# Kernel tuning notes

Hardware: AMD Instinct MI355X
Metric: run time of the kernel (lower is better)

The kernel has to match this reference:

```python
"""Hybrid bidirectional encoder trunk (Hymba-style parallel head groups), post-norm with DeepNorm.

Each layer:
  h      = x @ w_in                      single combined projection, columns split among
                                         [attn q | attn k | attn v | sgu u | sgu v]
  attn   = windowed GQA (|t-s| <= 128) with ALiBi distance penalty and per-head sink logit
  sgu    = chunked spatial gating unit: gelu -> u * (W_s @ LN(v) + b) over 128-position chunks
  x      = LayerNorm(alpha * x + concat(attn, sgu) @ w_o)
  x      = LayerNorm(alpha * x + SwiGLU(x))
Inputs : x_prompt (BATCH, SEQ, D_MODEL), x_sample (DEC_BATCH, DEC_SEQ, D_MODEL), weights stacked over DEPTH.
Outputs: (y_prompt (BATCH, SEQ, D_MODEL), y_sample (DEC_BATCH, DEC_SEQ, D_MODEL)).
"""
import math
import jax, jax.numpy as jnp
from jax import lax
import numpy as np

D_MODEL = 2048
BATCH = 8
SEQ = 2048
DEPTH = 1
DEC_BATCH = 4
DEC_SEQ = 2048

HEAD_DIM = 128
N_HEADS = 8
N_KV_HEADS = 2
ATTN_WIDTH = N_HEADS * HEAD_DIM
KV_WIDTH = N_KV_HEADS * HEAD_DIM
N_SGU_GROUPS = 8
SGU_GROUP_DIM = 128
SGU_WIDTH = N_SGU_GROUPS * SGU_GROUP_DIM
MIX_WIDTH = ATTN_WIDTH + SGU_WIDTH
IN_WIDTH = ATTN_WIDTH + 2 * KV_WIDTH + 2 * SGU_WIDTH
BLOCK = 128
WINDOW = 128
D_FF = int(math.ceil(8 * D_MODEL / 3 / 256) * 256)
LN_EPS = 1e-5
NEG_INF = -1e30
DEEPNORM_ALPHA = (2.0 * DEPTH) ** 0.25
DEEPNORM_BETA = (8.0 * DEPTH) ** -0.25


def _layer_norm(x, g, b):
    xf = x.astype(jnp.float32)
    mu = jnp.mean(xf, axis=-1, keepdims=True)
    xc = xf - mu
    var = jnp.mean(xc * xc, axis=-1, keepdims=True)
    y = xc * lax.rsqrt(var + LN_EPS) * g.astype(jnp.float32) + b.astype(jnp.float32)
    return y.astype(x.dtype)


def _alibi_slopes():
    h = np.arange(1, N_HEADS + 1, dtype=np.float32)
    return jnp.asarray(2.0 ** (-8.0 * h / N_HEADS), dtype=jnp.float32)


def _window_attention(q, k, v, sink):
    B, S, H, D = q.shape
    Hkv = k.shape[2]
    G = H // Hkv
    NC = S // BLOCK
    qb = q.reshape(B, NC, BLOCK, Hkv, G, D)
    pad = ((0, 0), (BLOCK, BLOCK), (0, 0), (0, 0))
    kp = jnp.pad(k, pad).reshape(B, NC + 2, BLOCK, Hkv, D)
    vp = jnp.pad(v, pad).reshape(B, NC + 2, BLOCK, Hkv, D)
    kb = jnp.concatenate([kp[:, :-2], kp[:, 1:-1], kp[:, 2:]], axis=2)
    vb = jnp.concatenate([vp[:, :-2], vp[:, 1:-1], vp[:, 2:]], axis=2)
    scale = 1.0 / math.sqrt(D)
    s = jnp.einsum('bcqhgd,bckhd->bchgqk', qb, kb,
                   preferred_element_type=jnp.float32) * scale
    rel = jnp.arange(3 * BLOCK)[None, :] - BLOCK - jnp.arange(BLOCK)[:, None]
    dist = jnp.abs(rel)
    kpos = jnp.arange(NC)[:, None] * BLOCK - BLOCK + jnp.arange(3 * BLOCK)[None, :]
    valid = (dist <= WINDOW)[None] & ((kpos >= 0) & (kpos < S))[:, None, :]
    slopes = _alibi_slopes().reshape(Hkv, G)
    s = s - slopes[:, :, None, None] * dist.astype(jnp.float32)
    s = jnp.where(valid[None, :, None, None], s, NEG_INF)
    sk = sink.astype(jnp.float32).reshape(Hkv, G)[None, None, :, :, None]
    m = jnp.maximum(jnp.max(s, axis=-1), sk)
    p = jnp.exp(s - m[..., None])
    den = jnp.sum(p, axis=-1) + jnp.exp(sk - m)
    w = (p / den[..., None]).astype(v.dtype)
    o = jnp.einsum('bchgqk,bckhd->bcqhgd', w, vb)
    return o.reshape(B, S, H * D)


def _chunk_sgu(z, ln_g, ln_b, w_s, b_s):
    B, S, _ = z.shape
    NC = S // BLOCK
    u, gv = z[..., :SGU_WIDTH], z[..., SGU_WIDTH:]
    gv = _layer_norm(gv, ln_g, ln_b)
    gv = gv.reshape(B, NC, BLOCK, N_SGU_GROUPS, SGU_GROUP_DIM)
    mixed = jnp.einsum('gts,bcsgd->bctgd', w_s.astype(gv.dtype), gv) + b_s.T[:, :, None].astype(gv.dtype)
    return u * mixed.reshape(B, S, SGU_WIDTH)


def _layer(x, w_in, ln_sgu_g, ln_sgu_b, w_s, b_s, attn_sink, w_o,
           ln1_g, ln1_b, w_gate, w_up, w_down, ln2_g, ln2_b):
    B, S, _ = x.shape
    h = x @ w_in
    o0 = ATTN_WIDTH
    o1 = o0 + KV_WIDTH
    o2 = o1 + KV_WIDTH
    q = h[..., :o0].reshape(B, S, N_HEADS, HEAD_DIM)
    k = h[..., o0:o1].reshape(B, S, N_KV_HEADS, HEAD_DIM)
    v = h[..., o1:o2].reshape(B, S, N_KV_HEADS, HEAD_DIM)
    attn = _window_attention(q, k, v, attn_sink)
    sgu = _chunk_sgu(jax.nn.gelu(h[..., o2:]), ln_sgu_g, ln_sgu_b, w_s, b_s)
    mix = jnp.concatenate([attn, sgu], axis=-1) @ w_o
    x = _layer_norm(DEEPNORM_ALPHA * x + mix, ln1_g, ln1_b)
    ff = (jax.nn.silu(x @ w_gate) * (x @ w_up)) @ w_down
    x = _layer_norm(DEEPNORM_ALPHA * x + ff, ln2_g, ln2_b)
    return x


def setup_inputs(seed: int = 0) -> dict:
    key = jax.random.key(seed)
    ks = jax.random.split(key, 16)
    f32 = jnp.float32
    nrm = lambda k, shape, s: jax.random.normal(k, shape, f32) * s
    return {
        "x_prompt": jax.random.normal(ks[0], (BATCH, SEQ, D_MODEL), f32),
        "x_sample": jax.random.normal(ks[1], (DEC_BATCH, DEC_SEQ, D_MODEL), f32),
        "w_in": nrm(ks[2], (DEPTH, D_MODEL, IN_WIDTH), D_MODEL ** -0.5),
        "ln_sgu_g": 1.0 + nrm(ks[3], (DEPTH, SGU_WIDTH), 0.01),
        "ln_sgu_b": nrm(ks[4], (DEPTH, SGU_WIDTH), 0.01),
        "w_s": nrm(ks[5], (DEPTH, N_SGU_GROUPS, BLOCK, BLOCK), BLOCK ** -0.5),
        "b_s": 1.0 + nrm(ks[6], (DEPTH, N_SGU_GROUPS, BLOCK), 0.01),
        "attn_sink": nrm(ks[7], (DEPTH, N_HEADS), 0.5),
        "w_o": nrm(ks[8], (DEPTH, MIX_WIDTH, D_MODEL), MIX_WIDTH ** -0.5 * DEEPNORM_BETA),
        "ln1_g": 1.0 + nrm(ks[9], (DEPTH, D_MODEL), 0.01),
        "ln1_b": nrm(ks[10], (DEPTH, D_MODEL), 0.01),
        "w_gate": nrm(ks[11], (DEPTH, D_MODEL, D_FF), D_MODEL ** -0.5),
        "w_up": nrm(ks[12], (DEPTH, D_MODEL, D_FF), D_MODEL ** -0.5),
        "w_down": nrm(ks[13], (DEPTH, D_FF, D_MODEL), D_FF ** -0.5 * DEEPNORM_BETA),
        "ln2_g": 1.0 + nrm(ks[14], (DEPTH, D_MODEL), 0.01),
        "ln2_b": nrm(ks[15], (DEPTH, D_MODEL), 0.01),
    }


def reference(x_prompt, x_sample, w_in, ln_sgu_g, ln_sgu_b, w_s, b_s, attn_sink, w_o,
              ln1_g, ln1_b, w_gate, w_up, w_down, ln2_g, ln2_b):
    y_prompt = x_prompt
    y_sample = x_sample
    for l in range(DEPTH):
        p = (w_in[l], ln_sgu_g[l], ln_sgu_b[l], w_s[l], b_s[l], attn_sink[l], w_o[l],
             ln1_g[l], ln1_b[l], w_gate[l], w_up[l], w_down[l], ln2_g[l], ln2_b[l])
        y_prompt = _layer(y_prompt, *p)
        y_sample = _layer(y_sample, *p)
    return (y_prompt, y_sample)
```

## Files before the change

### kernel.hip

```cpp
#include <hip/hip_runtime.h>
#include <hip/hip_cooperative_groups.h>
#include <cstdio>
#include <cstdint>
namespace cg = cooperative_groups;

namespace pg8 {
#define PG8_LAS __attribute__((address_space(3)))
typedef unsigned short bf16_t;
typedef short bf16x8 __attribute__((ext_vector_type(8)));
typedef float f32x4 __attribute__((ext_vector_type(4)));
typedef unsigned u32x4 __attribute__((ext_vector_type(4)));
constexpr int BM = 256, BK = 64, HALF = 128, HTB = HALF * BK * 2  , STAGE_BYTES = 8 * HTB, NXCD = 8, WGM = 8;

__host__ __device__ __forceinline__ int lds_byte(int r, int c) { const int st = (r >> 4) * 2 + (c >> 5), rr = r & 15, cc = c & 31, ob = rr * 64 + cc * 2; return st * 1024 + (ob ^ (((ob >> 9) & 1) << 5)); }
__host__ __device__ __forceinline__ void stage_rc(int b, int& R, int& C) { const int st = b / 1024, sb = b % 1024, swz = sb ^ (((sb >> 9) & 1) << 5); R = (st >> 1) * 16 + swz / 64; C = (st & 1) * 32 + (swz % 64) / 2; }
__host__ __device__ __forceinline__ int perm32(int rho) { const int n = rho >> 4, i = rho & 15; return 8 * (i >> 2) + 4 * n + (i & 3); }

struct Unit { int pm, pn; };
struct Gemm { const bf16_t* A; const bf16_t* Bt; int M, N, K; };

struct StaticOrder {
    int nM, nN, nwg, G, c;
    __host__ __device__ void init(int M, int N, int G_, int c_) { nM = M / BM; nN = N / BM; nwg = nM * nN; G = G_; c = c_; }
    __host__ __device__ bool next(int i, Unit& u) const {
        const long L = (long)i * G + c; if (L >= nwg) return false;
        int wgid = (int)L; { const int q = nwg / NXCD, r = nwg % NXCD, xcd = wgid % NXCD, off = wgid / NXCD; wgid = (xcd < r ? xcd * (q + 1) : r * (q + 1) + (xcd - r) * q) + off; }
        const int nig = WGM * nN, gid = wgid / nig, fm = gid * WGM, gsz = (nM - fm) < WGM ? (nM - fm) : WGM;
        u.pm = fm + ((wgid % nig) % gsz); u.pn = (wgid % nig) / gsz; return true;
    }
    __device__ __forceinline__ void a_ready(const Unit&) const {}
    __device__ __forceinline__ void done(const Unit&) const {}
};

__device__ __forceinline__ unsigned cvt_pk_bf16(float lo, float hi) { unsigned r; asm("v_cvt_pk_bf16_f32 %0, %1, %2" : "=v"(r) : "v"(lo), "v"(hi)); return r; }

template <class Epi, class Sched, bool ALIGN_EPI = false, bool SP2 = false>
__device__ __forceinline__ void gemm_phase(PG8_LAS unsigned char* lds, const Gemm g, const Sched& S, const Epi& E) {
    int tid_ = threadIdx.x; asm volatile("" : "+v"(tid_));
    const int tid = tid_, wid = __builtin_amdgcn_readfirstlane(tid >> 6), lane = tid & 63, wr = wid >> 2, wc = wid & 3, fr = lane & 15, fq = lane >> 4;
    const int K = g.K, nt = K / BK;
    unsigned voffA[2], voffB[2];
#pragma unroll
    for (int i = 0; i < 2; ++i) { int R, C; stage_rc(tid * 16 + i * 8192, R, C); const int Rb = Epi::PERM ? ((R & ~31) + perm32(R & 31)) : R;
        voffA[i] = (unsigned)(R * K + C) * 2u; voffB[i] = (unsigned)(Rb * K + C) * 2u; }
    const size_t kstep = (size_t)(BK * 2);
    const size_t hstep = (size_t)HALF * K * 2;
    const size_t tstep = 2 * hstep;
    const unsigned ldsw = (unsigned)wid * 1024u;
    const int aoff = lds_byte(wr * 64 + fr, fq * 8), boff = lds_byte(wc * 32 + fr, fq * 8);
#define PG8_SA(b, h) (((b) * 2 + (h)) * HTB)
#define PG8_SB(b, h) ((4 + (b) * 2 + (h)) * HTB)
#define PG8_STAGE(bufoff, gbase, voff) do { _Pragma("unroll") for (int _i = 0; _i < 2; ++_i) \
        __builtin_amdgcn_global_load_lds((const unsigned*)((const char*)(gbase) + (voff)[_i]), (PG8_LAS unsigned*)(lds + (bufoff) + ldsw + _i * 8192), 16, 0, 0); } while (0)
#define PG8_LDA(dst, b, h) do { _Pragma("unroll") for (int m = 0; m < 4; ++m) _Pragma("unroll") for (int k = 0; k < 2; ++k) dst[m][k] = *(const PG8_LAS bf16x8*)(lds + PG8_SA(b, h) + aoff + m * 2048 + k * 1024); } while (0)
#define PG8_LDB(dst, b, h) do { _Pragma("unroll") for (int n = 0; n < 2; ++n) _Pragma("unroll") for (int k = 0; k < 2; ++k) dst[n][k] = *(const PG8_LAS bf16x8*)(lds + PG8_SB(b, h) + boff + n * 2048 + k * 1024); } while (0)
#define PG8_MMA(ai, bj, At, Bt) do { __builtin_amdgcn_s_setprio(1); _Pragma("unroll") for (int m = 0; m < 4; ++m) _Pragma("unroll") for (int n = 0; n < 2; ++n) _Pragma("unroll") for (int k = 0; k < 2; ++k) \
        acc[ai][bj][m][n] = __builtin_amdgcn_mfma_f32_16x16x32_bf16(Bt[n][k], At[m][k], acc[ai][bj][m][n], 0, 0, 0); __builtin_amdgcn_s_setprio(0); } while (0)
#define PG8_WAIT_V(n) asm volatile("s_waitcnt vmcnt(" #n ")" ::: "memory")
#define PG8_WAIT_L(n) asm volatile("s_waitcnt lgkmcnt(" #n ")" ::: "memory")
#define PG8_BAR __builtin_amdgcn_s_barrier()
#define PG8_SCHED __builtin_amdgcn_sched_barrier(0)
    Unit cur, nxt; int ui = 0;
    if (!S.next(0, cur)) return;
    f32x4 acc[2][2][4][2];
#pragma unroll
    for (int a = 0; a < 2; ++a)
#pragma unroll
        for (int b = 0; b < 2; ++b)
#pragma unroll
            for (int m = 0; m < 4; ++m)
#pragma unroll
                for (int n = 0; n < 2; ++n) acc[a][b][m][n] = (f32x4){0.f, 0.f, 0.f, 0.f};
    bf16x8 At[4][2], B0[2][2], B1[2][2];
    const char* cA = (const char*)g.A + (size_t)cur.pm * tstep; const char* cB = (const char*)g.Bt + (size_t)cur.pn * tstep;
    S.a_ready(cur);
    if constexpr (SP2) {
        PG8_STAGE(PG8_SB(0, 0), cB, voffB); PG8_STAGE(PG8_SB(0, 1), cB + hstep, voffB); PG8_STAGE(PG8_SA(0, 0), cA, voffA); PG8_STAGE(PG8_SA(0, 1), cA + hstep, voffA);
        if (wr == 1) PG8_BAR;
        PG8_WAIT_V(2); PG8_BAR;
        PG8_STAGE(PG8_SB(1, 0), cB + kstep, voffB); PG8_STAGE(PG8_SA(1, 0), cA + kstep, voffA); PG8_STAGE(PG8_SB(1, 1), cB + hstep + kstep, voffB);
        PG8_WAIT_V(6); PG8_BAR;
    } else {
        PG8_STAGE(PG8_SB(0, 0), cB, voffB); PG8_STAGE(PG8_SA(0, 0), cA, voffA); PG8_STAGE(PG8_SB(0, 1), cB + hstep, voffB); PG8_STAGE(PG8_SA(0, 1), cA + hstep, voffA);
        if (wr == 1) PG8_BAR;
        PG8_WAIT_V(4); PG8_BAR;
        PG8_STAGE(PG8_SB(1, 0), cB + kstep, voffB); PG8_STAGE(PG8_SA(1, 0), cA + kstep, voffA); PG8_STAGE(PG8_SB(1, 1), cB + hstep + kstep, voffB);
        PG8_WAIT_V(6); PG8_BAR;
    }
    for (;;) {
        const bool has_next = S.next(ui + 1, nxt);
        const char* nA = has_next ? (const char*)g.A + (size_t)nxt.pm * tstep : cA; const char* nB = has_next ? (const char*)g.Bt + (size_t)nxt.pn * tstep : cB;
        for (int t = 0; t < nt; t += 2) {
            const bool last = (t == nt - 2);
            const char* a1 = cA + (size_t)(t + 1) * kstep;
            const char* a2 = last ? nA : cA + (size_t)(t + 2) * kstep; const char* b2 = last ? nB : cB + (size_t)(t + 2) * kstep;
            const char* a3 = a2 + kstep; const char* b3 = b2 + kstep;
            if (last && has_next) S.a_ready(nxt);
            if constexpr (SP2) {
            PG8_LDB(B0, 0, 0); PG8_LDB(B1, 0, 1); PG8_SCHED; PG8_LDA(At, 0, 0); PG8_STAGE(PG8_SA(1, 1), a1 + hstep, voffA);
            PG8_WAIT_V(8); PG8_WAIT_L(0); PG8_BAR; PG8_MMA(0, 0, At, B0); PG8_MMA(0, 1, At, B1); PG8_BAR; PG8_SCHED;
            PG8_LDA(At, 0, 1); PG8_STAGE(PG8_SB(0, 0), b2, voffB); PG8_STAGE(PG8_SB(0, 1), b2 + hstep, voffB); PG8_STAGE(PG8_SA(0, 0), a2, voffA);
            PG8_WAIT_V(8); PG8_WAIT_L(0); PG8_BAR; PG8_MMA(1, 0, At, B0); PG8_MMA(1, 1, At, B1); PG8_BAR; PG8_SCHED;
            PG8_LDB(B0, 1, 0); PG8_LDB(B1, 1, 1); PG8_SCHED; PG8_LDA(At, 1, 0); PG8_STAGE(PG8_SA(0, 1), a2 + hstep, voffA);
            PG8_WAIT_V(8); PG8_WAIT_L(0); PG8_BAR; PG8_MMA(0, 0, At, B0); PG8_MMA(0, 1, At, B1); PG8_BAR; PG8_SCHED;
            PG8_LDA(At, 1, 1); PG8_STAGE(PG8_SB(1, 0), b3, voffB); PG8_STAGE(PG8_SB(1, 1), b3 + hstep, voffB); PG8_STAGE(PG8_SA(1, 0), a3, voffA);
            PG8_WAIT_V(8); PG8_WAIT_L(0); PG8_BAR; PG8_MMA(1, 0, At, B0); PG8_MMA(1, 1, At, B1); PG8_BAR; PG8_SCHED;
            } else {
            PG8_LDB(B0, 0, 0); PG8_SCHED; PG8_LDA(At, 0, 0); PG8_STAGE(PG8_SA(1, 1), a1 + hstep, voffA);
            PG8_WAIT_L(8); PG8_BAR; PG8_WAIT_L(0); PG8_MMA(0, 0, At, B0); PG8_BAR; PG8_SCHED;
            PG8_LDB(B1, 0, 1); PG8_STAGE(PG8_SB(0, 0), b2, voffB);
            PG8_BAR; PG8_WAIT_L(0); PG8_MMA(0, 1, At, B1); PG8_BAR;
            PG8_LDA(At, 0, 1); PG8_STAGE(PG8_SA(0, 0), a2, voffA);
            PG8_BAR; PG8_WAIT_L(0); PG8_MMA(1, 0, At, B0); PG8_BAR; PG8_SCHED;
            PG8_STAGE(PG8_SB(0, 1), b2 + hstep, voffB);
            PG8_WAIT_V(6); PG8_BAR; PG8_MMA(1, 1, At, B1); PG8_BAR;
            PG8_LDB(B0, 1, 0); PG8_SCHED; PG8_LDA(At, 1, 0); PG8_STAGE(PG8_SA(0, 1), a2 + hstep, voffA);
            PG8_WAIT_L(8); PG8_BAR; PG8_WAIT_L(0); PG8_MMA(0, 0, At, B0); PG8_BAR; PG8_SCHED;
            PG8_LDB(B1, 1, 1); PG8_STAGE(PG8_SB(1, 0), b3, voffB);
            PG8_BAR; PG8_WAIT_L(0); PG8_MMA(0, 1, At, B1); PG8_BAR;
            PG8_LDA(At, 1, 1); PG8_STAGE(PG8_SA(1, 0), a3, voffA);
            PG8_BAR; PG8_WAIT_L(0); PG8_MMA(1, 0, At, B0); PG8_BAR; PG8_SCHED;
            PG8_STAGE(PG8_SB(1, 1), b3 + hstep, voffB);
            PG8_WAIT_V(6); PG8_BAR; PG8_MMA(1, 1, At, B1); PG8_BAR;
            }
        }
        if constexpr (ALIGN_EPI) { if (wr == 0) PG8_BAR; }
        E(acc, cur, wr, wc, fr, fq); S.done(cur);
        if (!has_next) break;
#pragma unroll
        for (int a = 0; a < 2; ++a)
#pragma unroll
            for (int b = 0; b < 2; ++b)
#pragma unroll
                for (int m = 0; m < 4; ++m)
#pragma unroll
                    for (int n = 0; n < 2; ++n) acc[a][b][m][n] = (f32x4){0.f, 0.f, 0.f, 0.f};
        cur = nxt; cA = nA; cB = nB; ++ui;
        if constexpr (ALIGN_EPI) { if (wr == 1) PG8_BAR; }
    }
    PG8_WAIT_V(0);
    if constexpr (!ALIGN_EPI) { if (wr == 0) PG8_BAR; }
    PG8_BAR;
#undef PG8_SA
#undef PG8_SB
#undef PG8_STAGE
#undef PG8_LDA
#undef PG8_LDB
#undef PG8_MMA
#undef PG8_WAIT_V
#undef PG8_WAIT_L
#undef PG8_BAR
#undef PG8_SCHED
}
}

constexpr int NWAVES = 8, NTHR = 512;
constexpr int M = 24576, MP = 16384, DM = 2048, NIN = 3584, DFF = 5632;
constexpr int COL_K = 1024, COL_V = 1280, COL_U = 1536, COL_GV = 2560;
constexpr int NGC = 192;
constexpr float LN_EPS = 1e-5f;
constexpr float ALPHA = 1.189207115002721f;
constexpr float LOG2E = 1.4426950408889634f;

constexpr size_t MiB = 1u << 20;
constexpr size_t WS_WSB = 0, WS_GST = 512 * 1024;
constexpr size_t WS_WIN = 1 * MiB, WS_WO = 15 * MiB, WS_W13 = 23 * MiB, WS_W2 = 67 * MiB, WS_ST1 = 89 * MiB;
constexpr size_t WS_XB = 90 * MiB;
constexpr size_t WS_H = 186 * MiB;
constexpr size_t WS_MIX = 354 * MiB;
constexpr size_t WS_HID = 186 * MiB;
constexpr size_t WS_END = 450 * MiB;
static_assert(WS_H + (size_t)M * NIN * 2 == WS_MIX && WS_MIX + (size_t)M * DM * 2 == WS_END && WS_HID + (size_t)M * DFF * 2 == WS_END, "ws map");

constexpr int LDS_BYTES = 131072 + 4096;

#define GAS __attribute__((address_space(1)))
#define LAS __attribute__((address_space(3)))
typedef unsigned short bf16;
typedef unsigned v4u __attribute__((ext_vector_type(4)));
typedef unsigned v2u __attribute__((ext_vector_type(2)));
typedef float f32x4 __attribute__((ext_vector_type(4)));
typedef float f32x2 __attribute__((ext_vector_type(2)));
typedef short bf16x8 __attribute__((ext_vector_type(8)));
using pg8::cvt_pk_bf16;
#define LDS_WAIT() asm volatile("s_waitcnt lgkmcnt(0)" ::: "memory")
__device__ __forceinline__ float bf_lo(unsigned w) { return __uint_as_float(w << 16); }
__device__ __forceinline__ float bf_hi(unsigned w) { return __uint_as_float(w & 0xffff0000u); }
__device__ __forceinline__ float wave_sum(float v) {
#pragma unroll
    for (int o = 1; o < 64; o <<= 1) v += __shfl_xor(v, o);
    return v;
}
__device__ __forceinline__ float gelu_tanh(float x) {
    const float t = x * (-2.3022082f + (-0.10294324f) * x * x);
    return x * __builtin_amdgcn_rcpf(1.0f + __builtin_amdgcn_exp2f(t));
}
__device__ __forceinline__ float silu_f(float x) { return x * __builtin_amdgcn_rcpf(1.0f + __builtin_amdgcn_exp2f(-LOG2E * x)); }

struct EpiH {
    static constexpr bool PERM = true;
    bf16* O; float* gst;
    __device__ __forceinline__ void operator()(const f32x4 (&acc)[2][2][4][2], const pg8::Unit& u, int wr, int wc, int fr, int fq) const {
        const int row0 = u.pm * 256 + wr * 64 + fr, col0 = u.pn * 256 + wc * 32 + 8 * fq;
        const bool act = u.pn >= 6, stat = u.pn >= 10;
#pragma unroll
        for (int ai = 0; ai < 2; ++ai)
#pragma unroll
            for (int m = 0; m < 4; ++m) { bf16* rowp = O + (size_t)(row0 + ai * 128 + m * 16) * NIN + col0;
                float rs = 0.f, rq = 0.f;
#pragma unroll
                for (int bj = 0; bj < 2; ++bj) { f32x4 v0 = acc[ai][bj][m][0], v1 = acc[ai][bj][m][1];
                    if (act) {
#pragma unroll
                        for (int i = 0; i < 4; ++i) { v0[i] = gelu_tanh(v0[i]); v1[i] = gelu_tanh(v1[i]); } }
                    v4u w; w.x = cvt_pk_bf16(v0[0], v0[1]); w.y = cvt_pk_bf16(v0[2], v0[3]); w.z = cvt_pk_bf16(v1[0], v1[1]); w.w = cvt_pk_bf16(v1[2], v1[3]);
                    *(v4u*)(rowp + bj * 128) = w;
                    if (stat) {
#pragma unroll
                        for (int t = 0; t < 4; ++t) { const float a = bf_lo(w[t]), b = bf_hi(w[t]); rs += a + b; rq += a * a + b * b; } } }
                if (stat) { rs += __shfl_xor(rs, 16); rs += __shfl_xor(rs, 32); rq += __shfl_xor(rq, 16); rq += __shfl_xor(rq, 32);
                    if (fq == 0) { float* gp = gst + 2 * (size_t)(row0 + ai * 128 + m * 16); unsafeAtomicAdd(gp, rs); unsafeAtomicAdd(gp + 1, rq); } } }
    }
};
struct EpiY1 {
    static constexpr bool PERM = false;
    const float* xp; const float* xs; float* Y;
    __device__ __forceinline__ void operator()(const f32x4 (&acc)[2][2][4][2], const pg8::Unit& u, int wr, int wc, int fr, int fq) const {
        const int row0 = u.pm * 256 + wr * 64 + fr, col0 = u.pn * 256 + wc * 32 + 4 * fq;
        const float* xb = (u.pm < MP / 256) ? xp : xs - (size_t)MP * DM;
#pragma unroll
        for (int ai = 0; ai < 2; ++ai)
#pragma unroll
            for (int m = 0; m < 4; ++m) { const size_t off = (size_t)(row0 + ai * 128 + m * 16) * DM + col0;
#pragma unroll
                for (int bj = 0; bj < 2; ++bj)
#pragma unroll
                    for (int n = 0; n < 2; ++n) { const f32x4 xv = *(const f32x4*)(xb + off + bj * 128 + n * 16);
                        *(f32x4*)(Y + off + bj * 128 + n * 16) = xv * ALPHA + acc[ai][bj][m][n]; } }
    }
};
struct EpiHid {
    static constexpr bool PERM = true;
    bf16* O;
    __device__ __forceinline__ void operator()(const f32x4 (&acc)[2][2][4][2], const pg8::Unit& u, int wr, int wc, int fr, int fq) const {
        const int row0 = u.pm * 256 + wr * 64 + fr, col0 = u.pn * 128 + wc * 32 + 8 * fq;
#pragma unroll
        for (int ai = 0; ai < 2; ++ai)
#pragma unroll
            for (int m = 0; m < 4; ++m) {
                const f32x4 g0 = acc[ai][0][m][0], g1 = acc[ai][0][m][1], u0 = acc[ai][1][m][0], u1 = acc[ai][1][m][1];
                float h[8];
#pragma unroll
                for (int i = 0; i < 4; ++i) { h[i] = silu_f(g0[i]) * u0[i]; h[4 + i] = silu_f(g1[i]) * u1[i]; }
                v4u w; w.x = cvt_pk_bf16(h[0], h[1]); w.y = cvt_pk_bf16(h[2], h[3]); w.z = cvt_pk_bf16(h[4], h[5]); w.w = cvt_pk_bf16(h[6], h[7]);
                *(v4u*)(O + (size_t)(row0 + ai * 128 + m * 16) * DFF + col0) = w; }
    }
};
struct EpiY2 {
    static constexpr bool PERM = false;
    float* Y; const float* st1; const float* g1; const float* b1;
    __device__ __forceinline__ void operator()(const f32x4 (&acc)[2][2][4][2], const pg8::Unit& u, int wr, int wc, int fr, int fq) const {
        const int row0 = u.pm * 256 + wr * 64 + fr, col0 = u.pn * 256 + wc * 32 + 4 * fq;
        f32x4 gv[2][2], bv[2][2];
#pragma unroll
        for (int bj = 0; bj < 2; ++bj)
#pragma unroll
            for (int n = 0; n < 2; ++n) { gv[bj][n] = *(const f32x4*)(g1 + col0 + bj * 128 + n * 16) * ALPHA; bv[bj][n] = *(const f32x4*)(b1 + col0 + bj * 128 + n * 16) * ALPHA; }
#pragma unroll
        for (int ai = 0; ai < 2; ++ai)
#pragma unroll
            for (int m = 0; m < 4; ++m) { const int r = row0 + ai * 128 + m * 16; const size_t off = (size_t)r * DM + col0;
                const f32x2 st = *(const f32x2*)(st1 + 2 * r);
#pragma unroll
                for (int bj = 0; bj < 2; ++bj)
#pragma unroll
                    for (int n = 0; n < 2; ++n) { const f32x4 yv = *(const f32x4*)(Y + off + bj * 128 + n * 16);
                        *(f32x4*)(Y + off + bj * 128 + n * 16) = ((yv - st.x) * st.y) * gv[bj][n] + bv[bj][n] + acc[ai][bj][m][n]; } }
    }
};

__device__ __forceinline__ void p0_transpose_item(const float* W, int K, int N, bf16* WT, int drow0, int k0, int n0, LAS float* scr, int lane) {
#pragma unroll 8
    for (int i = 0; i < 32; ++i) { const int kk = 2 * i + (lane >> 5); scr[kk * 33 + (lane & 31)] = W[(size_t)(k0 + kk) * N + n0 + (lane & 31)]; }
    LDS_WAIT(); asm volatile("" ::: "memory");
    const int c = lane & 7;
#pragma unroll
    for (int j = 0; j < 4; ++j) { const int n = (lane >> 3) + 8 * j; const LAS float* s = scr + (8 * c) * 33 + n;
        v4u o; o.x = cvt_pk_bf16(s[0 * 33], s[1 * 33]); o.y = cvt_pk_bf16(s[2 * 33], s[3 * 33]); o.z = cvt_pk_bf16(s[4 * 33], s[5 * 33]); o.w = cvt_pk_bf16(s[6 * 33], s[7 * 33]);
        *(v4u*)(WT + (size_t)(drow0 + n) * K + k0 + 8 * c) = o; }
    LDS_WAIT(); asm volatile("" ::: "memory");
}

struct Args { const float* in[16]; float* out; unsigned char* ws; };

template <bool FINAL>
__device__ __forceinline__ void ln_rows(const float* src, float* dstf, bf16* dstb, float* stats, const float* g, const float* b, int gw, int NGW, int lane) {
    f32x4 gg[8], bb[8];
#pragma unroll
    for (int j = 0; j < 8; ++j) { gg[j] = ((const f32x4*)g)[lane + 64 * j]; bb[j] = ((const f32x4*)b)[lane + 64 * j]; }
    for (int m = gw; m < M; m += NGW) {
        const f32x4* xr = (const f32x4*)(src + (size_t)m * DM) + lane;
        f32x4 v[8]; float s = 0.f;
#pragma unroll
        for (int j = 0; j < 8; ++j) { v[j] = xr[64 * j]; s += (v[j].x + v[j].y) + (v[j].z + v[j].w); }
        const float mean = wave_sum(s) * (1.f / DM); float s2 = 0.f;
#pragma unroll
        for (int j = 0; j < 8; ++j) { v[j] = v[j] - mean; s2 += (v[j].x * v[j].x + v[j].y * v[j].y) + (v[j].z * v[j].z + v[j].w * v[j].w); }
        const float rstd = 1.f / sqrtf(wave_sum(s2) * (1.f / DM) + LN_EPS);
        if (FINAL) {
            f32x4* o = (f32x4*)(dstf + (size_t)m * DM) + lane;
#pragma unroll
            for (int j = 0; j < 8; ++j) o[64 * j] = (v[j] * rstd) * gg[j] + bb[j];
        } else {
            v2u* o = (v2u*)(dstb + (size_t)m * DM) + lane;
#pragma unroll
            for (int j = 0; j < 8; ++j) { const f32x4 y = (v[j] * rstd) * gg[j] + bb[j]; v2u w; w.x = cvt_pk_bf16(y.x, y.y); w.y = cvt_pk_bf16(y.z, y.w); o[64 * j] = w; }
            if (lane == 0) { stats[2 * m] = mean; stats[2 * m + 1] = rstd; }
        }
    }
}

constexpr int VT_PITCH = 784;
__device__ __forceinline__ void attn_head_scores(const LAS unsigned char* kbase, const bf16x8 (&qf)[4], int swz, int p0, float rel0f, float nslope2, float sink2, float pen0, float pen2, v4u (&pf)[9], float& inv) {
    f32x4 S[18];
#pragma unroll
    for (int j = 0; j < 18; ++j) {
        S[j] = (f32x4){0.f, 0.f, 0.f, 0.f};
#pragma unroll
        for (int ks = 0; ks < 4; ++ks) { const bf16x8 kf = *(const LAS bf16x8*)(kbase + (j >> 1) * 8192 + (j & 1) * 1024 + (((4 * ks) ^ swz) << 4));
            S[j] = __builtin_amdgcn_mfma_f32_16x16x32_bf16(kf, qf[ks], S[j], 0, 0, 0); }
        if (j & 1) __builtin_amdgcn_sched_barrier(0);
    }
    const float sc2 = 0.08838834764831845f * LOG2E;
    float mx = sink2;
    asm volatile("" : "+v"(rel0f));
#pragma unroll
    for (int t = 0; t < 9; ++t) { const int p = p0 + t; const float pen = p < 4 ? pen0 : (p >= 8 ? pen2 : 0.f);
#pragma unroll
        for (int e = 0; e < 2; ++e)
#pragma unroll
            for (int i = 0; i < 4; ++i) { const float relf = rel0f + (float)(32 * t + 4 * e + i);
                float sv = __builtin_fmaf(S[2 * t + e][i], sc2, __builtin_fmaf(__builtin_fabsf(relf), nslope2, pen));
                if (t == 0 || t == 8) sv = (__builtin_fabsf(relf) > 128.f) ? -1e30f : sv;
                S[2 * t + e][i] = sv; mx = fmaxf(mx, sv); } }
    mx = fmaxf(mx, __shfl_xor(mx, 16)); mx = fmaxf(mx, __shfl_xor(mx, 32));
    float sum = 0.f;
#pragma unroll
    for (int j = 0; j < 18; ++j)
#pragma unroll
        for (int i = 0; i < 4; ++i) { const float p = __builtin_amdgcn_exp2f(S[j][i] - mx); S[j][i] = p; sum += p; }
    sum += __shfl_xor(sum, 16); sum += __shfl_xor(sum, 32);
    inv = 1.0f / (sum + __builtin_amdgcn_exp2f(sink2 - mx));
#pragma unroll
    for (int t = 0; t < 9; ++t) { pf[t].x = cvt_pk_bf16(S[2 * t][0], S[2 * t][1]); pf[t].y = cvt_pk_bf16(S[2 * t][2], S[2 * t][3]);
        pf[t].z = cvt_pk_bf16(S[2 * t + 1][0], S[2 * t + 1][1]); pf[t].w = cvt_pk_bf16(S[2 * t + 1][2], S[2 * t + 1][3]); }
}
__device__ __forceinline__ void attn_head_pv(const LAS unsigned char* vbase, const v4u (&pf)[9], float inv, bf16* Og) {
#pragma unroll
    for (int dt = 0; dt < 8; ++dt) {
        f32x4 o = (f32x4){0.f, 0.f, 0.f, 0.f};
#pragma unroll
        for (int t = 0; t < 9; ++t) { const bf16x8 vf = *(const LAS bf16x8*)(vbase + 16 * dt * VT_PITCH + 64 * t);
            o = __builtin_amdgcn_mfma_f32_16x16x32_bf16(vf, __builtin_bit_cast(bf16x8, pf[t]), o, 0, 0, 0); }
        v2u w; w.x = cvt_pk_bf16(o[0] * inv, o[1] * inv); w.y = cvt_pk_bf16(o[2] * inv, o[3] * inv);
        *(v2u*)(Og + 16 * dt) = w;
        __builtin_amdgcn_sched_barrier(0);
    }
}
__device__ __forceinline__ void vt_write(LAS unsigned char* lds, const v4u (&in)[8], int dblk, int key0) {
#pragma unroll
    for (int i = 0; i < 8; ++i) { v4u o;
#pragma unroll
        for (int t = 0; t < 4; ++t) { const unsigned a = in[2 * t][i >> 1], b = in[2 * t + 1][i >> 1];
            o[t] = (i & 1) ? ((a >> 16) | (b & 0xffff0000u)) : ((a & 0xffffu) | (b << 16)); }
        *(LAS v4u*)(lds + (8 * dblk + i) * VT_PITCH + key0 * 2) = o; }
}
__device__ __forceinline__ void attn_unit(LAS unsigned char* lds, const bf16* H, bf16* MIX, const float* sink, int gc, int kv, int hp) {
    int tid_ = threadIdx.x; asm volatile("" : "+v"(tid_));
    const int tid = tid_, lane = tid & 63, wave = __builtin_amdgcn_readfirstlane(tid >> 6);
    const int c = gc & 15, fr = lane & 15, fq = lane >> 4, hA = 4 * kv + 2 * hp, hB = hA + 1;
    const int rowq0 = gc * 128, roww0 = rowq0 - 128;
    const bool v0 = (c != 0), v2 = (c != 15);
    const int p0 = wave >> 1;
    __syncthreads();
    {
        const bf16* Kg = H + COL_K + 128 * kv;
#pragma unroll
        for (int it = 0; it < 12; ++it) { const int ch = tid + it * NTHR, row = ch >> 4, cc = ch & 15, kb = row >> 7;
            const int grow = roww0 + row + ((kb == 0 && !v0) ? 128 : 0) - ((kb == 2 && !v2) ? 128 : 0);
            const v4u v = *(const v4u*)(Kg + (size_t)grow * NIN + cc * 8);
            const int g = (((row >> 3) & 3) << 2) | (row & 3);
            *(LAS v4u*)(lds + row * 256 + ((cc ^ g) << 4)) = v; }
    }
    bf16x8 qfA[4], qfB[4];
    { const bf16* Qg = H + (size_t)(rowq0 + 16 * wave + fr) * NIN + 128 * hA + 8 * fq;
#pragma unroll
      for (int ks = 0; ks < 4; ++ks) { qfA[ks] = *(const bf16x8*)(Qg + 32 * ks); qfB[ks] = *(const bf16x8*)(Qg + 128 + 32 * ks); } }
    const int r = tid & 255, sblk = r >> 4, dblk = r & 15;
    v4u vin0[8], vin1[8];
    { const bf16* Vg = H + COL_V + 128 * kv + 8 * dblk;
      const int kb = tid >> 8, key0 = 128 * kb + 8 * sblk, grow = roww0 + key0 + ((kb == 0 && !v0) ? 128 : 0);
#pragma unroll
      for (int jj = 0; jj < 8; ++jj) vin0[jj] = *(const v4u*)(Vg + (size_t)(grow + jj) * NIN);
      if (wave < 4) { const int grow2 = roww0 + 256 + 8 * sblk - (v2 ? 0 : 128);
#pragma unroll
          for (int jj = 0; jj < 8; ++jj) vin1[jj] = *(const v4u*)(Vg + (size_t)(grow2 + jj) * NIN); } }
    __syncthreads();
    const int qi = 16 * wave + fr;
    float rel0f = (float)(32 * p0 + 8 * fq - 128 - qi);
    asm volatile("" : "+v"(rel0f));
    const float pen0 = v0 ? 0.f : -1e30f, pen2 = v2 ? 0.f : -1e30f;
    const LAS unsigned char* kbase = lds + (32 * p0 + 8 * (fr >> 2) + (fr & 3)) * 256;
    const int swz = fq ^ fr;
    v4u pfA[9], pfB[9]; float invA, invB;
    attn_head_scores(kbase, qfA, swz, p0, rel0f, -__builtin_amdgcn_exp2f(-(float)(hA + 1)) * LOG2E, sink[hA] * LOG2E, pen0, pen2, pfA, invA);
    attn_head_scores(kbase, qfB, swz, p0, rel0f, -__builtin_amdgcn_exp2f(-(float)(hB + 1)) * LOG2E, sink[hB] * LOG2E, pen0, pen2, pfB, invB);
    __syncthreads();
    vt_write(lds, vin0, dblk, 128 * (tid >> 8) + 8 * sblk);
    if (wave < 4) vt_write(lds, vin1, dblk, 256 + 8 * sblk);
    __syncthreads();
    const LAS unsigned char* vbase = lds + fr * VT_PITCH + 64 * p0 + 16 * fq;
    bf16* Og = MIX + (size_t)(rowq0 + 16 * wave + fr) * DM + 128 * hA + 4 * fq;
    attn_head_pv(vbase, pfA, invA, Og);
    attn_head_pv(vbase, pfB, invB, Og + 128);
}

constexpr int GT_PITCH = 272, GT_BYTES = 128 * GT_PITCH;
__device__ __forceinline__ void sgu_pair(LAS unsigned char* lds, const bf16* H, bf16* MIX, const float* lng, const float* lnb, const bf16* wsb, const float* b_s, const float* gst, int gc, int gp) {
    int tid_ = threadIdx.x; asm volatile("" : "+v"(tid_));
    const int tid = tid_, lane = tid & 63, wave = __builtin_amdgcn_readfirstlane(tid >> 6);
    const int r0 = gc * 128, fr = lane & 15, fq = lane >> 4;
    __syncthreads();
    { const int gsel = tid >> 8, r = tid & 255, sblk = r >> 4, dblk = r & 15, g = 2 * gp + gsel, ch0 = 128 * g + 8 * dblk;
      const f32x4 ga = *(const f32x4*)(lng + ch0), gb = *(const f32x4*)(lng + ch0 + 4), ba = *(const f32x4*)(lnb + ch0), bb = *(const f32x4*)(lnb + ch0 + 4);
      const float gam[8] = {ga.x, ga.y, ga.z, ga.w, gb.x, gb.y, gb.z, gb.w}, bet[8] = {ba.x, ba.y, ba.z, ba.w, bb.x, bb.y, bb.z, bb.w};
      v4u in[8]; f32x2 st[8];
#pragma unroll
      for (int jj = 0; jj < 8; ++jj) { in[jj] = *(const v4u*)(H + (size_t)(r0 + 8 * sblk + jj) * NIN + COL_GV + ch0); st[jj] = *(const f32x2*)(gst + 2 * (size_t)(r0 + 8 * sblk + jj)); }
#pragma unroll
      for (int jj = 0; jj < 8; ++jj) { const float mean = st[jj].x * (1.f / 1024.f), var = fmaxf(st[jj].y * (1.f / 1024.f) - mean * mean, 0.f); st[jj].x = mean; st[jj].y = 1.f / sqrtf(var + LN_EPS); }
#pragma unroll
      for (int i = 0; i < 8; ++i) { v4u o;
#pragma unroll
          for (int t = 0; t < 4; ++t) { const unsigned a = in[2 * t][i >> 1], b = in[2 * t + 1][i >> 1];
              const float xa = (i & 1) ? bf_hi(a) : bf_lo(a), xb = (i & 1) ? bf_hi(b) : bf_lo(b);
              o[t] = cvt_pk_bf16((xa - st[2 * t].x) * st[2 * t].y * gam[i] + bet[i], (xb - st[2 * t + 1].x) * st[2 * t + 1].y * gam[i] + bet[i]); }
          *(LAS v4u*)(lds + gsel * GT_BYTES + (8 * dblk + i) * GT_PITCH + 16 * sblk) = o; } }
    const int gsel = wave >> 2, tq = wave & 3, g = 2 * gp + gsel;
    bf16x8 wf[2][4];
#pragma unroll
    for (int tt = 0; tt < 2; ++tt)
#pragma unroll
        for (int ks = 0; ks < 4; ++ks) wf[tt][ks] = *(const bf16x8*)(wsb + (size_t)(g * 128 + 32 * tq + 16 * tt + fr) * 128 + 32 * ks + 8 * fq);
    __syncthreads();
    const LAS unsigned char* Gb = lds + gsel * GT_BYTES + fr * GT_PITCH + 16 * fq;
    const float bias0 = b_s[g * 128 + 32 * tq + fr], bias1 = b_s[g * 128 + 32 * tq + 16 + fr];
#pragma unroll
    for (int dt = 0; dt < 8; ++dt) {
        f32x4 a0 = (f32x4){0.f, 0.f, 0.f, 0.f}, a1 = a0;
#pragma unroll
        for (int ks = 0; ks < 4; ++ks) { const bf16x8 gf = *(const LAS bf16x8*)(Gb + 16 * dt * GT_PITCH + 64 * ks);
            a0 = __builtin_amdgcn_mfma_f32_16x16x32_bf16(gf, wf[0][ks], a0, 0, 0, 0);
            a1 = __builtin_amdgcn_mfma_f32_16x16x32_bf16(gf, wf[1][ks], a1, 0, 0, 0); }
#pragma unroll
        for (int tt = 0; tt < 2; ++tt) { const int t = 32 * tq + 16 * tt + fr; const float bias = tt ? bias1 : bias0; const f32x4 a = tt ? a1 : a0;
            const v2u uu = *(const v2u*)(H + (size_t)(r0 + t) * NIN + COL_U + 128 * g + 16 * dt + 4 * fq);
            v2u w; w.x = cvt_pk_bf16(bf_lo(uu.x) * (a[0] + bias), bf_hi(uu.x) * (a[1] + bias)); w.y = cvt_pk_bf16(bf_lo(uu.y) * (a[2] + bias), bf_hi(uu.y) * (a[3] + bias));
            *(v2u*)(MIX + (size_t)(r0 + t) * DM + 1024 + 128 * g + 16 * dt + 4 * fq) = w; }
    }
}

#ifndef PH_MASK
#define PH_MASK 0xff
#endif
#ifndef DUP_MASK
#define DUP_MASK 0
#endif
#define REP(k) for (int rep_ = 0; rep_ < (((DUP_MASK >> (k)) & 1) ? 2 : 1); ++rep_, (rep_ < (((DUP_MASK >> (k)) & 1) ? 2 : 1) ? grid.sync() : (void)0))
__global__ void __launch_bounds__(NTHR, 2) fwd_megakernel(Args args) {
    extern __shared__ __attribute__((aligned(16))) unsigned char lds_raw[];
    cg::grid_group grid = cg::this_grid();
    LAS unsigned char* lds = (LAS unsigned char*)lds_raw;
    const int tid = threadIdx.x, lane = tid & 63, wave = __builtin_amdgcn_readfirstlane(tid >> 6);
    const int G = gridDim.x, bx = blockIdx.x;
    const int vcu = (G % 8 == 0) ? (bx % 8) * (G / 8) + bx / 8 : bx;
    unsigned char* ws = args.ws;
    const float* xp = args.in[0]; const float* xs = args.in[1];
    const float* w_in = args.in[2]; const float* ln_sgu_g = args.in[3]; const float* ln_sgu_b = args.in[4]; const float* w_s = args.in[5]; const float* b_s = args.in[6];
    const float* sink = args.in[7]; const float* w_o = args.in[8]; const float* ln1_g = args.in[9]; const float* ln1_b = args.in[10];
    const float* w_gate = args.in[11]; const float* w_up = args.in[12]; const float* w_down = args.in[13]; const float* ln2_g = args.in[14]; const float* ln2_b = args.in[15];
    float* out = args.out;
    bf16* WIN_T = (bf16*)(ws + WS_WIN); bf16* WO_T = (bf16*)(ws + WS_WO); bf16* W13_T = (bf16*)(ws + WS_W13); bf16* W2_T = (bf16*)(ws + WS_W2);
    float* ST1 = (float*)(ws + WS_ST1); float* GST = (float*)(ws + WS_GST); bf16* WSB = (bf16*)(ws + WS_WSB);
    bf16* XB = (bf16*)(ws + WS_XB); bf16* Hb = (bf16*)(ws + WS_H); bf16* MIX = (bf16*)(ws + WS_MIX); bf16* HID = (bf16*)(ws + WS_HID);
    const int gw = vcu * NWAVES + wave, NGW = G * NWAVES;

    REP(0) if constexpr ((PH_MASK & 1) != 0) {
        LAS float* scr = (LAS float*)(lds + wave * 16384);
        constexpr int I_IN = (DM / 64) * (NIN / 32), I_O = (DM / 64) * (DM / 32), I_G = (DM / 64) * (DFF / 32), I_D = (DFF / 64) * (DM / 32);
        constexpr int NITEMS = I_IN + I_O + 2 * I_G + I_D;
        for (int it = gw; it < NITEMS; it += NGW) {
            int r = it;
            if (r < I_IN) { const int nb = r % (NIN / 32), kb = r / (NIN / 32); p0_transpose_item(w_in, DM, NIN, WIN_T, 32 * nb, 64 * kb, 32 * nb, scr, lane); continue; } r -= I_IN;
            if (r < I_O) { const int nb = r % (DM / 32), kb = r / (DM / 32); p0_transpose_item(w_o, DM, DM, WO_T, 32 * nb, 64 * kb, 32 * nb, scr, lane); continue; } r -= I_O;
            if (r < 2 * I_G) { const int up = r >= I_G ? 1 : 0; if (up) r -= I_G; const int nb = r % (DFF / 32), kb = r / (DFF / 32), n0 = 32 * nb;
                p0_transpose_item(up ? w_up : w_gate, DM, DFF, W13_T, (n0 >> 7) * 256 + up * 128 + (n0 & 127), 64 * kb, n0, scr, lane); continue; } r -= 2 * I_G;
            { const int nb = r % (DM / 32), kb = r / (DM / 32); p0_transpose_item(w_down, DFF, DM, W2_T, 32 * nb, 64 * kb, 32 * nb, scr, lane); }
        }
        { const int gt = bx * NTHR + tid;
          if (gt < M * 2 / 4) ((f32x4*)GST)[gt] = (f32x4){0.f, 0.f, 0.f, 0.f};
          if (gt < 8 * 128 * 128 / 8) { const f32x4 a = *(const f32x4*)(w_s + 8 * gt), b = *(const f32x4*)(w_s + 8 * gt + 4);
              v4u w; w.x = cvt_pk_bf16(a.x, a.y); w.y = cvt_pk_bf16(a.z, a.w); w.z = cvt_pk_bf16(b.x, b.y); w.w = cvt_pk_bf16(b.z, b.w); *(v4u*)(WSB + 8 * gt) = w; } }
        const size_t n8 = (size_t)M * DM / 8, nthr = (size_t)G * NTHR;
        for (size_t i = (size_t)bx * NTHR + tid; i < n8; i += nthr) { const size_t e = i * 8;
            const float* src = (e < (size_t)MP * DM) ? xp + e : xs + (e - (size_t)MP * DM);
            const f32x4 a = *(const f32x4*)src, b = *(const f32x4*)(src + 4);
            v4u w; w.x = cvt_pk_bf16(a.x, a.y); w.y = cvt_pk_bf16(a.z, a.w); w.z = cvt_pk_bf16(b.x, b.y); w.w = cvt_pk_bf16(b.z, b.w);
            *(v4u*)(XB + e) = w; }
    }
    grid.sync();
    REP(1) if constexpr ((PH_MASK & 2) != 0) { pg8::Gemm g{XB, WIN_T, M, NIN, DM}; pg8::StaticOrder S; S.init(M, NIN, G, bx); EpiH E{Hb, GST};
      pg8::gemm_phase<EpiH, pg8::StaticOrder, true, true>(lds, g, S, E); }
    grid.sync();
    REP(2) if constexpr ((PH_MASK & 4) != 0) {
      for (int it = vcu; it < NGC * 8; it += G) {
#ifndef NO_ATTN
        if (it < NGC * 4) attn_unit(lds, Hb, MIX, sink, it >> 2, (it >> 1) & 1, it & 1);
#endif
#ifndef NO_SGU
        if (it >= NGC * 4) { const int a = it - NGC * 4; sgu_pair(lds, Hb, MIX, ln_sgu_g, ln_sgu_b, WSB, b_s, GST, a >> 2, a & 3); }
#endif
    } }
    grid.sync();
    REP(3) if constexpr ((PH_MASK & 8) != 0) { pg8::Gemm g{MIX, WO_T, M, DM, DM}; pg8::StaticOrder S; S.init(M, DM, G, bx); EpiY1 E{xp, xs, out};
      pg8::gemm_phase<EpiY1, pg8::StaticOrder, true, true>(lds, g, S, E); }
    grid.sync();
    REP(4) if constexpr ((PH_MASK & 16) != 0) ln_rows<false>(out, nullptr, XB, ST1, ln1_g, ln1_b, gw, NGW, lane);
    grid.sync();
    REP(5) if constexpr ((PH_MASK & 32) != 0) { pg8::Gemm g{XB, W13_T, M, 2 * DFF, DM}; pg8::StaticOrder S; S.init(M, 2 * DFF, G, bx); EpiHid E{HID};
      pg8::gemm_phase<EpiHid, pg8::StaticOrder, true, true>(lds, g, S, E); }
    grid.sync();
    if constexpr ((PH_MASK & 64) != 0) { pg8::Gemm g{HID, W2_T, M, DM, DFF}; pg8::StaticOrder S; S.init(M, DM, G, bx); EpiY2 E{out, ST1, ln1_g, ln1_b};
      pg8::gemm_phase<EpiY2, pg8::StaticOrder, true, true>(lds, g, S, E); }
    grid.sync();
    if constexpr ((PH_MASK & 128) != 0) ln_rows<true>(out, out, nullptr, nullptr, ln2_g, ln2_b, gw, NGW, lane);
}

extern "C" void kernel_launch(void* const* d_in, const int* in_sizes, int n_in, void* d_out, int out_size, void* d_ws, size_t ws_size, hipStream_t stream) {
    static int grid = 0;
    if (grid == 0) {
        if (n_in != 16 || out_size != M * DM || ws_size < WS_END) { fprintf(stderr, "kernel_launch: unexpected shapes (n_in %d, out %d, ws %zu)\n", n_in, out_size, ws_size); grid = -1; return; }
        int dev = 0, cus = 0, per_cu = 0;
        hipGetDevice(&dev);
        hipDeviceGetAttribute(&cus, hipDeviceAttributeMultiprocessorCount, dev);
        if (hipFuncSetAttribute((const void*)fwd_megakernel, hipFuncAttributeMaxDynamicSharedMemorySize, LDS_BYTES) != hipSuccess) { fprintf(stderr, "kernel_launch: hipFuncSetAttribute failed\n"); grid = -1; return; }
        if (hipOccupancyMaxActiveBlocksPerMultiprocessor(&per_cu, (const void*)fwd_megakernel, NTHR, LDS_BYTES) != hipSuccess || per_cu < 1) { fprintf(stderr, "kernel_launch: occupancy query says %d\n", per_cu); per_cu = 1; }
        (void)hipGetLastError();
        grid = cus;
        fprintf(stderr, "kernel_launch: grid %d (cus %d, per_cu %d)\n", grid, cus, per_cu);
    }
    if (grid < 0) return;
    Args a{};
    for (int i = 0; i < 16; ++i) a.in[i] = (const float*)d_in[i];
    a.out = (float*)d_out; a.ws = (unsigned char*)d_ws;
    void* kargs[] = {&a};
    hipError_t e = hipLaunchCooperativeKernel((const void*)fwd_megakernel, dim3(grid), dim3(NTHR), kargs, LDS_BYTES, stream);
    if (e != hipSuccess) fprintf(stderr, "kernel_launch: cooperative launch failed: %s (grid %d)\n", hipGetErrorString(e), grid);
}
```

Baseline: 2.238 ms.

## Replace cooperative grid.sync with hierarchical per-XCD atomic barrier

Replaces six of the seven grid-wide cooperative syncs with a custom two-level barrier. Blocks first count in per-XCD counters, and one leader per XCD then joins a top-level counter, so global atomic traffic is meant to shrink to one arrival per XCD. It also switches the GST stat atomics to relaxed agent-scope adds and adds probe hooks (DUP_MASK bits, SYNC_PROBE). It risks correctness through memory ordering and a timeout-based escape from spinning, and it depends on block 0 zeroing the barrier words before the first grid.sync.

```diff
diff --git a/kernel.hip b/kernel.hip
--- a/kernel.hip
+++ b/kernel.hip
@@ -163,7 +163,7 @@
 constexpr float LOG2E = 1.4426950408889634f;
 
 constexpr size_t MiB = 1u << 20;
-constexpr size_t WS_WSB = 0, WS_GST = 512 * 1024;
+constexpr size_t WS_WSB = 0, WS_GST = 512 * 1024, WS_BAR = 768 * 1024;
 constexpr size_t WS_WIN = 1 * MiB, WS_WO = 15 * MiB, WS_W13 = 23 * MiB, WS_W2 = 67 * MiB, WS_ST1 = 89 * MiB;
 constexpr size_t WS_XB = 90 * MiB;
 constexpr size_t WS_H = 186 * MiB;
@@ -219,7 +219,7 @@
 #pragma unroll
                         for (int t = 0; t < 4; ++t) { const float a = bf_lo(w[t]), b = bf_hi(w[t]); rs += a + b; rq += a * a + b * b; } } }
                 if (stat) { rs += __shfl_xor(rs, 16); rs += __shfl_xor(rs, 32); rq += __shfl_xor(rq, 16); rq += __shfl_xor(rq, 32);
-                    if (fq == 0) { float* gp = gst + 2 * (size_t)(row0 + ai * 128 + m * 16); unsafeAtomicAdd(gp, rs); unsafeAtomicAdd(gp + 1, rq); } } }
+                    if (fq == 0) { float* gp = gst + 2 * (size_t)(row0 + ai * 128 + m * 16); __hip_atomic_fetch_add(gp, rs, __ATOMIC_RELAXED, __HIP_MEMORY_SCOPE_AGENT); __hip_atomic_fetch_add(gp + 1, rq, __ATOMIC_RELAXED, __HIP_MEMORY_SCOPE_AGENT); } } }
     }
 };
 struct EpiY1 {
@@ -470,13 +470,75 @@
     }
 }
 
+#define XB_TMO      128
+#define XB_XCNT(j)  (256  + 64 * (j))
+#define XB_XSUB(j)  (1280 + 64 * (j))
+#define XB_XGEN(j)  (2304 + 64 * (j))
+#define XB_TOP      3328
+#define XB_TOPGEN   3392
+#define XCD_BAR_WORDS 3456
+#define XB_SPIN_CAP (1u << 18)
+__device__ __forceinline__ unsigned xb_ld(unsigned* p)              { return __hip_atomic_load(p, __ATOMIC_RELAXED, __HIP_MEMORY_SCOPE_AGENT); }
+__device__ __forceinline__ unsigned xb_add(unsigned* p, unsigned v) { return __hip_atomic_fetch_add(p, v, __ATOMIC_RELAXED, __HIP_MEMORY_SCOPE_AGENT); }
+__device__ __forceinline__ unsigned xb_xcc_id() { return (unsigned)__builtin_amdgcn_s_getreg((3 << 11) | 20) & 0xFu; }
+#define XB_SPIN(cond, bar) do { unsigned _sp = 0; while (cond) { __builtin_amdgcn_s_sleep(1); \
+    if ((++_sp & 255u) == 0u) { if (xb_ld(&(bar)[XB_TMO])) break; if (_sp > XB_SPIN_CAP) { atomicAdd(&(bar)[XB_TMO], 1u); break; } } } } while (0)
+struct XcdBarrier { unsigned* bar; unsigned x; volatile LAS unsigned* st; };
+__device__ __forceinline__ XcdBarrier xcd_barrier_post(unsigned* bar, volatile LAS unsigned* st) {
+    XcdBarrier b; b.bar = bar; b.x = xb_xcc_id(); b.st = st;
+    if (threadIdx.x == 0) (void)xb_add(&bar[XB_XCNT(b.x)], 1u);
+    return b;
+}
+__device__ __forceinline__ void xcd_barrier_complete(unsigned* bar, unsigned x, unsigned& nloc, unsigned& nx) {
+    const unsigned G = gridDim.x * gridDim.y * gridDim.z;
+    unsigned sum, cnt, mine, sp = 0u;
+    for (;;) {
+        sum = 0u; cnt = 0u; mine = 0u;
+#pragma unroll
+        for (unsigned j = 0; j < 16; ++j) { const unsigned c = xb_ld(&bar[XB_XCNT(j)]); sum += c; cnt += (c > 0u) ? 1u : 0u; mine = (j == x) ? c : mine; }
+        if (sum == G) break;
+        __builtin_amdgcn_s_sleep(1);
+        if ((++sp & 255u) == 0u) { if (xb_ld(&bar[XB_TMO])) break; if (sp > XB_SPIN_CAP) { atomicAdd(&bar[XB_TMO], 1u); break; } }
+    }
+    nloc = mine > 0u ? mine : 1u; nx = cnt > 0u ? cnt : 1u;
+}
+__device__ __forceinline__ void xcd_barrier(const XcdBarrier& b) {
+    asm volatile("s_waitcnt vmcnt(0)" ::: "memory");
+    __syncthreads();
+    if (threadIdx.x == 0) {
+        unsigned* bar = b.bar;
+        __builtin_amdgcn_s_waitcnt(0);
+        unsigned nloc = b.st[0], nx = b.st[1];
+        if (nloc == 0u) { xcd_barrier_complete(bar, b.x, nloc, nx); b.st[0] = nloc; b.st[1] = nx; }
+        const unsigned old = xb_add(&bar[XB_XSUB(b.x)], 1u);
+        const unsigned gen = old / nloc;
+        if (old + 1u == (gen + 1u) * nloc) {
+            __builtin_amdgcn_fence(__ATOMIC_RELEASE, "agent");
+            asm volatile("s_waitcnt vmcnt(0)" ::: "memory");
+            const unsigned og = xb_add(&bar[XB_TOP], 1u);
+            const unsigned tg = og / nx;
+            if (og + 1u == (tg + 1u) * nx) xb_add(&bar[XB_TOPGEN], 1u);
+            else XB_SPIN(xb_ld(&bar[XB_TOPGEN]) == tg, bar);
+            __builtin_amdgcn_fence(__ATOMIC_ACQUIRE, "agent");
+            xb_add(&bar[XB_XGEN(b.x)], 1u);
+            asm volatile("s_waitcnt vmcnt(0)" ::: "memory");
+        } else {
+            XB_SPIN(xb_ld(&bar[XB_XGEN(b.x)]) == gen, bar);
+            __builtin_amdgcn_fence(__ATOMIC_ACQUIRE, "agent");
+            asm volatile("s_waitcnt vmcnt(0)" ::: "memory");
+        }
+    }
+    __syncthreads();
+}
+
 #ifndef PH_MASK
 #define PH_MASK 0xff
 #endif
 #ifndef DUP_MASK
 #define DUP_MASK 0
 #endif
-#define REP(k) for (int rep_ = 0; rep_ < (((DUP_MASK >> (k)) & 1) ? 2 : 1); ++rep_, (rep_ < (((DUP_MASK >> (k)) & 1) ? 2 : 1) ? grid.sync() : (void)0))
+#define GSYNC() xcd_barrier(xbar)
+#define REP(k) for (int rep_ = 0; rep_ < (((DUP_MASK >> (k)) & 1) ? 2 : 1); ++rep_, (rep_ < (((DUP_MASK >> (k)) & 1) ? 2 : 1) ? GSYNC() : (void)0))
 __global__ void __launch_bounds__(NTHR, 2) fwd_megakernel(Args args) {
     extern __shared__ __attribute__((aligned(16))) unsigned char lds_raw[];
     cg::grid_group grid = cg::this_grid();
@@ -494,8 +556,11 @@
     float* ST1 = (float*)(ws + WS_ST1); float* GST = (float*)(ws + WS_GST); bf16* WSB = (bf16*)(ws + WS_WSB);
     bf16* XB = (bf16*)(ws + WS_XB); bf16* Hb = (bf16*)(ws + WS_H); bf16* MIX = (bf16*)(ws + WS_MIX); bf16* HID = (bf16*)(ws + WS_HID);
     const int gw = vcu * NWAVES + wave, NGW = G * NWAVES;
-
-    REP(0) if constexpr ((PH_MASK & 1) != 0) {
+    if (tid < 2) ((volatile LAS unsigned*)(lds + 131072 + 2048))[tid] = 0u;
+    if (bx == 0) for (int i = tid; i < XCD_BAR_WORDS; i += NTHR) ((unsigned*)(ws + WS_BAR))[i] = 0u;
+    __syncthreads();
+
+    if constexpr ((PH_MASK & 1) != 0) {
         LAS float* scr = (LAS float*)(lds + wave * 16384);
         constexpr int I_IN = (DM / 64) * (NIN / 32), I_O = (DM / 64) * (DM / 32), I_G = (DM / 64) * (DFF / 32), I_D = (DFF / 64) * (DM / 32);
         constexpr int NITEMS = I_IN + I_O + 2 * I_G + I_D;
@@ -519,30 +584,34 @@
             *(v4u*)(XB + e) = w; }
     }
     grid.sync();
+    const XcdBarrier xbar = xcd_barrier_post((unsigned*)(ws + WS_BAR), (volatile LAS unsigned*)(lds + 131072 + 2048));
     REP(1) if constexpr ((PH_MASK & 2) != 0) { pg8::Gemm g{XB, WIN_T, M, NIN, DM}; pg8::StaticOrder S; S.init(M, NIN, G, bx); EpiH E{Hb, GST};
       pg8::gemm_phase<EpiH, pg8::StaticOrder, true, true>(lds, g, S, E); }
-    grid.sync();
+    GSYNC();
     REP(2) if constexpr ((PH_MASK & 4) != 0) {
       for (int it = vcu; it < NGC * 8; it += G) {
 #ifndef NO_ATTN
-        if (it < NGC * 4) attn_unit(lds, Hb, MIX, sink, it >> 2, (it >> 1) & 1, it & 1);
+        if (it < NGC * 4) { attn_unit(lds, Hb, MIX, sink, it >> 2, (it >> 1) & 1, it & 1); if (DUP_MASK & 64) attn_unit(lds, Hb, MIX, sink, it >> 2, (it >> 1) & 1, it & 1); }
 #endif
 #ifndef NO_SGU
-        if (it >= NGC * 4) { const int a = it - NGC * 4; sgu_pair(lds, Hb, MIX, ln_sgu_g, ln_sgu_b, WSB, b_s, GST, a >> 2, a & 3); }
+        if (it >= NGC * 4) { const int a = it - NGC * 4; sgu_pair(lds, Hb, MIX, ln_sgu_g, ln_sgu_b, WSB, b_s, GST, a >> 2, a & 3); if (DUP_MASK & 128) sgu_pair(lds, Hb, MIX, ln_sgu_g, ln_sgu_b, WSB, b_s, GST, a >> 2, a & 3); }
 #endif
     } }
-    grid.sync();
+    GSYNC();
     REP(3) if constexpr ((PH_MASK & 8) != 0) { pg8::Gemm g{MIX, WO_T, M, DM, DM}; pg8::StaticOrder S; S.init(M, DM, G, bx); EpiY1 E{xp, xs, out};
       pg8::gemm_phase<EpiY1, pg8::StaticOrder, true, true>(lds, g, S, E); }
-    grid.sync();
+    GSYNC();
     REP(4) if constexpr ((PH_MASK & 16) != 0) ln_rows<false>(out, nullptr, XB, ST1, ln1_g, ln1_b, gw, NGW, lane);
-    grid.sync();
+    GSYNC();
     REP(5) if constexpr ((PH_MASK & 32) != 0) { pg8::Gemm g{XB, W13_T, M, 2 * DFF, DM}; pg8::StaticOrder S; S.init(M, 2 * DFF, G, bx); EpiHid E{HID};
       pg8::gemm_phase<EpiHid, pg8::StaticOrder, true, true>(lds, g, S, E); }
-    grid.sync();
+    GSYNC();
     if constexpr ((PH_MASK & 64) != 0) { pg8::Gemm g{HID, W2_T, M, DM, DFF}; pg8::StaticOrder S; S.init(M, DM, G, bx); EpiY2 E{out, ST1, ln1_g, ln1_b};
       pg8::gemm_phase<EpiY2, pg8::StaticOrder, true, true>(lds, g, S, E); }
-    grid.sync();
+    GSYNC();
+#ifdef SYNC_PROBE
+    for (int i = 0; i < 16; ++i) GSYNC();
+#endif
     if constexpr ((PH_MASK & 128) != 0) ln_rows<true>(out, out, nullptr, nullptr, ln2_g, ln2_b, gw, NGW, lane);
 }
 
```

Result: faster. 2.103 ms (-6.0%).
